# Optimization experiments

Measured on AMD Instinct MI355X. Metric: run time of the kernel, lower is better.

The kernel has to match this reference:

```python
"""Hybrid conditioned decoder trunk: DEPTH post-norm (DeepNorm) layers. In each layer one combined
input projection feeds three parallel causal head groups (RetNet chunkwise retention, HGRN2 gated
linear recurrence with state expansion, Mamba-2 SSD). Their outputs are concatenated and passed
through one output projection. A squared-ReLU MLP follows. Both sub-layers are modulated by the
per-sequence conditioning vector c through adaLN shift/scale/gate.

Inputs:  x (BATCH, SEQ, D_MODEL) f32, c (BATCH, D_MODEL) f32, positions (BATCH, SEQ) int32, params.
Output:  (BATCH, SEQ, D_MODEL)
"""
import math
import jax, jax.numpy as jnp
from jax import lax
import numpy as np

D_MODEL = 2048
BATCH = 4
SEQ = 2048
DEPTH = 4

D_MIX = D_MODEL
RET_HEADS = 4
RET_DIM = D_MIX // 4
RET_HEAD_DIM = RET_DIM // RET_HEADS
RET_CHUNK = 128
ROPE_BASE = 10000.0
HG_HEADS = 4
HG_DIM = D_MIX // 4
HG_HEAD_DIM = HG_DIM // HG_HEADS
HG_CHUNK = 64
M_DIM = D_MIX - RET_DIM - HG_DIM
M_HEAD_DIM = 64
M_HEADS = M_DIM // M_HEAD_DIM
M_GROUPS = 2
M_STATE = 128
M_CONV = 4
M_CHUNK = 128
M_CONV_DIM = M_DIM + 2 * M_GROUPS * M_STATE
D_FF = 4 * D_MODEL
DEEPNORM_ALPHA = (2 * DEPTH) ** 0.25
DEEPNORM_BETA = (8 * DEPTH) ** -0.25
LN_EPS = 1e-5
RMS_EPS = 1e-6
N_ADA = 6
IN_SPLITS = (RET_DIM, RET_DIM, RET_DIM, RET_DIM,
             HG_DIM, HG_DIM, HG_DIM, HG_DIM,
             M_DIM, M_CONV_DIM, M_HEADS)
IN_COLS = 4 * RET_DIM + 4 * HG_DIM + M_DIM + M_CONV_DIM + M_HEADS


def layer_norm(x, g, b):
    xf = x.astype(jnp.float32)
    mu = jnp.mean(xf, axis=-1, keepdims=True)
    var = jnp.mean(jnp.square(xf - mu), axis=-1, keepdims=True)
    return ((xf - mu) * lax.rsqrt(var + LN_EPS) * g + b).astype(x.dtype)


def rms_norm(x):
    xf = x.astype(jnp.float32)
    return xf * lax.rsqrt(jnp.mean(jnp.square(xf), axis=-1, keepdims=True) + RMS_EPS)


def rotary(positions):
    inv_freq = 1.0 / (ROPE_BASE ** jnp.linspace(0.0, 1.0, RET_HEAD_DIM // 2, dtype=jnp.float32))
    ang = positions[..., None].astype(jnp.float32) * inv_freq
    return jnp.cos(ang)[:, :, None, :], jnp.sin(ang)[:, :, None, :]


def apply_rotary(t, cos, sin):
    half = t.shape[-1] // 2
    t1, t2 = t[..., :half], t[..., half:]
    return jnp.concatenate([t1 * cos - t2 * sin, t1 * sin + t2 * cos], axis=-1)


def chunked_scalar_decay(q, k, v, log_a, chunk):
    """S_t = a_t S_{t-1} + k_t v_t^T ; o_t = S_t^T q_t, a_t scalar per head.
    q, k: (B, L, H, N); v: (B, L, H, P); log_a: (B, L, H). Chunkwise (SSD) form."""
    b, l, h, n = q.shape
    p = v.shape[-1]
    nc = l // chunk
    q = q.reshape(b, nc, chunk, h, n)
    k = k.reshape(b, nc, chunk, h, n)
    v = v.reshape(b, nc, chunk, h, p)
    cum = jnp.cumsum(log_a.astype(jnp.float32).reshape(b, nc, chunk, h), axis=2)
    mask = jnp.tril(jnp.ones((chunk, chunk), bool))[None, None, :, :, None]
    seg = cum[:, :, :, None, :] - cum[:, :, None, :, :]
    decay = jnp.exp(jnp.where(mask, seg, -jnp.inf))
    scores = jnp.einsum('bcihn,bcjhn->bcijh', q, k) * decay
    y_intra = jnp.einsum('bcijh,bcjhp->bcihp', scores, v)
    k_end = k * jnp.exp(cum[:, :, -1:, :] - cum)[..., None]
    states = jnp.einsum('bcjhn,bcjhp->bchnp', k_end, v)
    chunk_decay = jnp.exp(cum[:, :, -1, :])

    def step(s, inp):
        st, dc = inp
        return dc[..., None, None] * s + st, s

    s0 = jnp.zeros((b, h, n, p), jnp.float32)
    _, s_prev = lax.scan(step, s0, (jnp.moveaxis(states, 1, 0), jnp.moveaxis(chunk_decay, 1, 0)))
    s_prev = jnp.moveaxis(s_prev, 0, 1)
    y_inter = jnp.einsum('bcihn,bchnp->bcihp', q * jnp.exp(cum)[..., None], s_prev)
    return (y_intra + y_inter).reshape(b, l, h, p)


def chunked_vector_decay(q, k, v, log_f, chunk):
    """S_t = diag(f_t) S_{t-1} + k_t v_t^T ; o_t = S_t^T q_t, f_t per key channel.
    q, k, log_f: (B, L, H, K); v: (B, L, H, V). Chunks scanned sequentially, exact intra-chunk decay."""
    b, l, h, dk = q.shape
    dv = v.shape[-1]
    nc = l // chunk

    def to_chunks(t):
        return jnp.moveaxis(t.reshape(b, nc, chunk, *t.shape[2:]), 1, 0)

    mask = jnp.tril(jnp.ones((chunk, chunk), bool))[None, :, :, None, None]

    def step(state, inp):
        qc, kc, vc, gc = inp
        cum = jnp.cumsum(gc, axis=1)
        rel = jnp.exp(jnp.where(mask, cum[:, :, None] - cum[:, None], -jnp.inf))
        scores = jnp.einsum('bihd,bjhd,bijhd->bijh', qc, kc, rel)
        y = (jnp.einsum('bijh,bjhv->bihv', scores, vc)
             + jnp.einsum('bihd,bhdv->bihv', qc * jnp.exp(cum), state))
        total = cum[:, -1]
        state = (jnp.exp(total)[..., None] * state
                 + jnp.einsum('bjhd,bjhv->bhdv', kc * jnp.exp(total[:, None] - cum), vc))
        return state, y

    s0 = jnp.zeros((b, h, dk, dv), jnp.float32)
    _, y = lax.scan(step, s0, (to_chunks(q), to_chunks(k), to_chunks(v),
                               to_chunks(log_f.astype(jnp.float32))))
    return jnp.moveaxis(y, 0, 1).reshape(b, l, h, dv)


def retention(q, k, v, g, positions):
    b, l, _ = q.shape
    q = q.reshape(b, l, RET_HEADS, RET_HEAD_DIM)
    k = k.reshape(b, l, RET_HEADS, RET_HEAD_DIM)
    v = v.reshape(b, l, RET_HEADS, RET_HEAD_DIM)
    cos, sin = rotary(positions)
    q = apply_rotary(q, cos, sin)
    k = apply_rotary(k, cos, sin) * (RET_HEAD_DIM ** -0.5)
    log_gamma = jnp.log(1.0 - jnp.exp2(-5.0 - jnp.arange(RET_HEADS, dtype=jnp.float32)))
    log_a = jnp.broadcast_to(log_gamma, (b, l, RET_HEADS))
    o = rms_norm(chunked_scalar_decay(q, k, v, log_a, RET_CHUNK))
    return jax.nn.silu(g.astype(jnp.float32)) * o.reshape(b, l, RET_DIM)


def hgrn2(q, f_raw, i, g, lb, norm_w):
    b, l, _ = q.shape
    f = lb + (1.0 - lb) * jax.nn.sigmoid(f_raw.astype(jnp.float32))
    log_f = jnp.log(f)
    k = 1.0 - f
    shp = (b, l, HG_HEADS, HG_HEAD_DIM)
    o = chunked_vector_decay(q.reshape(shp), k.reshape(shp), i.reshape(shp), log_f.reshape(shp), HG_CHUNK)
    o = rms_norm(o).reshape(b, l, HG_DIM) * norm_w
    return o * jax.nn.silu(g.astype(jnp.float32))


def causal_conv(u, w, bias):
    out = lax.conv_general_dilated(u, w.astype(u.dtype)[:, None, :], window_strides=(1,),
                                   padding=[(M_CONV - 1, 0)],
                                   dimension_numbers=('NWC', 'WIO', 'NWC'),
                                   feature_group_count=u.shape[-1])
    return out + bias


def mamba2(z, xbc, dt_raw, conv_w, conv_b, dt_bias, a_log, d_skip, norm_w):
    b, l, _ = z.shape
    xbc = jax.nn.silu(causal_conv(xbc, conv_w, conv_b))
    xs, bm, cm = jnp.split(xbc, [M_DIM, M_DIM + M_GROUPS * M_STATE], axis=-1)
    xs = xs.reshape(b, l, M_HEADS, M_HEAD_DIM)
    rep = M_HEADS // M_GROUPS
    bm = jnp.repeat(bm.reshape(b, l, M_GROUPS, M_STATE), rep, axis=2)
    cm = jnp.repeat(cm.reshape(b, l, M_GROUPS, M_STATE), rep, axis=2)
    dt = jax.nn.softplus(dt_raw.astype(jnp.float32) + dt_bias)
    a = -jnp.exp(a_log.astype(jnp.float32))
    y = chunked_scalar_decay(cm, bm, xs * dt[..., None], dt * a, M_CHUNK)
    y = y + xs * d_skip[:, None]
    y = y.reshape(b, l, M_DIM) * jax.nn.silu(z.astype(jnp.float32))
    y = rms_norm(y.reshape(b, l, M_GROUPS, M_DIM // M_GROUPS)).reshape(b, l, M_DIM)
    return y * norm_w


def hybrid_mixer(h, positions, lb, w_in, w_out, hg_norm_w, conv_w, conv_b, dt_bias, a_log, d_skip, m_norm_w):
    proj = h @ w_in
    idx = [int(s) for s in np.cumsum(IN_SPLITS)[:-1]]
    rq, rk, rv, rg, hq, hf, hi, hg, mz, mxbc, mdt = jnp.split(proj, idx, axis=-1)
    o_ret = retention(rq, rk, rv, rg, positions)
    o_hg = hgrn2(hq, hf, hi, hg, lb, hg_norm_w)
    o_m = mamba2(mz, mxbc, mdt, conv_w, conv_b, dt_bias, a_log, d_skip, m_norm_w)
    o = jnp.concatenate([o_ret, o_hg, o_m], axis=-1).astype(h.dtype)
    return o @ w_out


def setup_inputs(seed: int = 0) -> dict:
    key = jax.random.key(seed)
    ks = jax.random.split(key, 20)
    f32 = jnp.float32
    nrm = lambda k, shp, s: jax.random.normal(k, shp, f32) * s
    dt0 = jnp.exp(jax.random.uniform(ks[12], (DEPTH, M_HEADS), f32, math.log(1e-3), math.log(1e-1)))
    return {
        "x": nrm(ks[0], (BATCH, SEQ, D_MODEL), 1.0),
        "c": nrm(ks[1], (BATCH, D_MODEL), 1.0),
        "positions": jnp.tile(jnp.arange(SEQ, dtype=jnp.int32)[None], (BATCH, 1)),
        "lb_logits": nrm(ks[2], (DEPTH, HG_DIM), 0.1),
        "w_in": nrm(ks[3], (DEPTH, D_MODEL, IN_COLS), D_MODEL ** -0.5),
        "w_out": nrm(ks[4], (DEPTH, D_MIX, D_MODEL), D_MIX ** -0.5 * DEEPNORM_BETA),
        "w_ada": nrm(ks[5], (DEPTH, D_MODEL, N_ADA * D_MODEL), 0.3 * D_MODEL ** -0.5),
        "b_ada": nrm(ks[6], (DEPTH, N_ADA * D_MODEL), 0.02),
        "ln_g": 1.0 + nrm(ks[7], (DEPTH, 2, D_MODEL), 0.02),
        "ln_b": nrm(ks[8], (DEPTH, 2, D_MODEL), 0.02),
        "hg_norm_w": 1.0 + nrm(ks[9], (DEPTH, HG_DIM), 0.02),
        "m_conv_w": nrm(ks[10], (DEPTH, M_CONV, M_CONV_DIM), M_CONV ** -0.5),
        "m_conv_b": nrm(ks[11], (DEPTH, M_CONV_DIM), 0.02),
        "m_dt_bias": dt0 + jnp.log(-jnp.expm1(-dt0)),
        "m_a_log": jnp.log(jax.random.uniform(ks[13], (DEPTH, M_HEADS), f32, 1.0, 16.0)),
        "m_d": 1.0 + nrm(ks[14], (DEPTH, M_HEADS), 0.02),
        "m_norm_w": 1.0 + nrm(ks[15], (DEPTH, M_DIM), 0.02),
        "w1": nrm(ks[16], (DEPTH, D_MODEL, D_FF), D_MODEL ** -0.5),
        "w2": nrm(ks[17], (DEPTH, D_FF, D_MODEL), D_FF ** -0.5 * DEEPNORM_BETA),
    }


def reference(x, c, positions, lb_logits, w_in, w_out, w_ada, b_ada, ln_g, ln_b, hg_norm_w,
              m_conv_w, m_conv_b, m_dt_bias, m_a_log, m_d, m_norm_w, w1, w2):
    p = jax.nn.softmax(lb_logits.astype(jnp.float32), axis=0)
    lbs = jnp.cumsum(p, axis=0) - p[0]
    cond = jax.nn.silu(c)
    for l in range(DEPTH):
        ada = (cond @ w_ada[l] + b_ada[l])[:, None, :]
        sh_m, sc_m, g_m, sh_f, sc_f, g_f = jnp.split(ada, N_ADA, axis=-1)
        h = x * (1.0 + sc_m) + sh_m
        y = hybrid_mixer(h, positions, lbs[l], w_in[l], w_out[l], hg_norm_w[l], m_conv_w[l],
                         m_conv_b[l], m_dt_bias[l], m_a_log[l], m_d[l], m_norm_w[l])
        x = layer_norm(DEEPNORM_ALPHA * x + (1.0 + g_m) * y, ln_g[l, 0], ln_b[l, 0])
        h = x * (1.0 + sc_f) + sh_f
        y = jnp.square(jax.nn.relu(h @ w1[l])) @ w2[l]
        x = layer_norm(DEEPNORM_ALPHA * x + (1.0 + g_f) * y, ln_g[l, 1], ln_b[l, 1])
    return x
```

## Files before the change

### kernel.hip

```cpp
#include <hip/hip_runtime.h>
#include <cstdio>
#include <cstdint>
namespace pg8 {
#define PG8_LAS __attribute__((address_space(3)))
typedef unsigned short bf16_t;
typedef short bf16x8 __attribute__((ext_vector_type(8)));
typedef float f32x4 __attribute__((ext_vector_type(4)));
typedef unsigned u32x4 __attribute__((ext_vector_type(4)));
constexpr int BM = 256, BK = 64, HALF = 128, HTB = HALF * BK * 2  , STAGE_BYTES = 8 * HTB, NXCD = 8, WGM = 8;

__host__ __device__ __forceinline__ int lds_byte(int r, int c) { const int st = (r >> 4) * 2 + (c >> 5), rr = r & 15, cc = c & 31, ob = rr * 64 + cc * 2; return st * 1024 + (ob ^ (((ob >> 9) & 1) << 5)); }
__host__ __device__ __forceinline__ void stage_rc(int b, int& R, int& C) { const int st = b / 1024, sb = b % 1024, swz = sb ^ (((sb >> 9) & 1) << 5); R = (st >> 1) * 16 + swz / 64; C = (st & 1) * 32 + (swz % 64) / 2; }
__host__ __device__ __forceinline__ int perm32(int rho) { const int n = rho >> 4, i = rho & 15; return 8 * (i >> 2) + 4 * n + (i & 3); }

struct Unit { int pm, pn; };
struct Gemm { const bf16_t* A; const bf16_t* Bt; int M, N, K; };

struct StaticOrder {
    int nM, nN, nwg, G, c;
    __host__ __device__ void init(int M, int N, int G_, int c_) { nM = M / BM; nN = N / BM; nwg = nM * nN; G = G_; c = c_; }
    __host__ __device__ bool next(int i, Unit& u) const {
        const long L = (long)i * G + c; if (L >= nwg) return false;
        int wgid = (int)L; { const int q = nwg / NXCD, r = nwg % NXCD, xcd = wgid % NXCD, off = wgid / NXCD; wgid = (xcd < r ? xcd * (q + 1) : r * (q + 1) + (xcd - r) * q) + off; }
        const int nig = WGM * nN, gid = wgid / nig, fm = gid * WGM, gsz = (nM - fm) < WGM ? (nM - fm) : WGM;
// ... 157 lines not shown
            PG8_WAIT_L(8); PG8_BAR; PG8_WAIT_L(0); PG8_MMA(0, 0, At, B0); PG8_BAR; PG8_SCHED;
            PG8_LDB(B1, 0, 1); PG8_STAGE(PG8_SB(0, 0), b2, voffB);
            PG8_BAR; PG8_WAIT_L(0); PG8_MMA(0, 1, At, B1); PG8_BAR;
            PG8_LDA(At, 0, 1); PG8_STAGE(PG8_SA(0, 0), a2, voffA);
            PG8_BAR; PG8_WAIT_L(0); PG8_MMA(1, 0, At, B0); PG8_BAR; PG8_SCHED;
            PG8_STAGE(PG8_SB(0, 1), b2 + hstep, voffB);
            PG8_WAIT_V(6); PG8_BAR; PG8_MMA(1, 1, At, B1); PG8_BAR;
            PG8_LDB(B0, 1, 0); PG8_SCHED; PG8_LDA(At, 1, 0); PG8_STAGE(PG8_SA(0, 1), a2 + hstep, voffA);
            PG8_WAIT_L(8); PG8_BAR; PG8_WAIT_L(0); PG8_MMA(0, 0, At, B0); PG8_BAR; PG8_SCHED;
            PG8_LDB(B1, 1, 1); PG8_STAGE(PG8_SB(1, 0), b3, voffB);
            PG8_BAR; PG8_WAIT_L(0); PG8_MMA(0, 1, At, B1); PG8_BAR;
            PG8_LDA(At, 1, 1); PG8_STAGE(PG8_SA(1, 0), a3, voffA);
            PG8_BAR; PG8_WAIT_L(0); PG8_MMA(1, 0, At, B0); PG8_BAR; PG8_SCHED;
            PG8_STAGE(PG8_SB(1, 1), b3 + hstep, voffB);
            PG8_WAIT_V(6); PG8_BAR; PG8_MMA(1, 1, At, B1); PG8_BAR;
            }
        }
        if constexpr (ALIGN_EPI) { if (wr == 0) PG8_BAR; }
        if constexpr (!Epi::AFTER_DRAIN) { E(acc, cur, wr, wc, fr, fq); S.done(cur); }
        if (!has_next) break;
#pragma unroll
        for (int a = 0; a < 2; ++a)
#pragma unroll
            for (int b = 0; b < 2; ++b)
#pragma unroll
                for (int m = 0; m < 4; ++m)
#pragma unroll
                    for (int n = 0; n < 2; ++n) acc[a][b][m][n] = (f32x4){0.f, 0.f, 0.f, 0.f};
        cur = nxt; cA = nA; cB = nB; ++ui;
        if constexpr (ALIGN_EPI) { if (wr == 1) PG8_BAR; }
    }
    PG8_WAIT_V(0);
    if constexpr (!ALIGN_EPI) { if (wr == 0) PG8_BAR; }
    PG8_BAR;
    if constexpr (Epi::AFTER_DRAIN) { E.fused(acc, cur, wr, wc, fr, fq, lds, wid, lane); S.done(cur); }
#undef PG8_SA
#undef PG8_SB
#undef PG8_STAGE
#undef PG8_LDA
#undef PG8_LDB
#undef PG8_MMA
#undef PG8_WAIT_V
#undef PG8_WAIT_L
#undef PG8_BAR
#undef PG8_SCHED
}
}
#ifndef PG8_SP2
#define PG8_SP2 true
#endif
#ifndef PG8_ALIGN
#define PG8_ALIGN true
#endif
#ifndef MIXER_NAIVE
#define MIXER_NAIVE 0
#endif
#ifndef MK_PER_PHASE
#define MK_PER_PHASE 0
#endif

constexpr int NWAVES = 8;
constexpr int BATCH = 4, SEQ = 2048, D = 2048, DEPTH = 4, M = BATCH * SEQ;
constexpr int IN_COLS = 6672, NPROJ = 6912, DFF = 8192, NADA = 6 * D;
constexpr int C_RQ = 0, C_RK = 512, C_RV = 1024, C_RG = 1536, C_HQ = 2048, C_HF = 2560, C_HI = 3072, C_HG = 3584, C_MZ = 4096, C_MX = 5120, C_MB = 6144, C_MC = 6400, C_DT = 6656;
constexpr int MCONV = 1536;
constexpr float LN_EPS = 1e-5f, RMS_EPS = 1e-6f;
constexpr float ALPHA = 1.681792830507429f;
constexpr int PH_PER_LAYER = 9, N_PHASES = 2 + DEPTH * PH_PER_LAYER;

constexpr size_t MiB = 1u << 20;
constexpr size_t WS_CTL = 0, CTL_ZERO_BYTES = 1 * MiB;
constexpr size_t WS_ADA = 1 * MiB, WS_LBS = 2 * MiB, WS_DTRAW = 3 * MiB, WS_COS = 4 * MiB, WS_SIN = 6 * MiB;
constexpr size_t WS_WIN = 8 * MiB, WS_WOUT = 116 * MiB, WS_W1 = 148 * MiB, WS_W2 = 276 * MiB;
constexpr size_t WS_H = 404 * MiB, WS_Y = 436 * MiB, WS_O = 468 * MiB, WS_T = 500 * MiB, WS_X = 564 * MiB, WS_PROJ = 628 * MiB, WS_U = 736 * MiB;
constexpr size_t WS_NQ = 864 * MiB, WS_NK = 904 * MiB, WS_NV = 944 * MiB, WS_NF = 1008 * MiB, WS_NDT = 1024 * MiB, WS_NDA = 1025 * MiB, WS_END = 1026 * MiB;
static_assert(WS_WIN + (size_t)DEPTH * NPROJ * D * 2 <= WS_WOUT && WS_PROJ + (size_t)M * NPROJ * 2 <= WS_U && WS_U + (size_t)M * DFF * 2 <= WS_NQ, "d_ws map");
constexpr size_t WS_STAT = 2 * MiB + 512 * 1024;
constexpr int CW_BAR = 4096;

constexpr int LDSCTL_OFF = 0, MISC_OFF = LDSCTL_OFF + 320, LDSCTL_BYTES = 1024;
constexpr int RING_OFF = LDSCTL_BYTES, RING_BYTES = 146432;
constexpr int LDS_BYTES = 147456;

#define GAS __attribute__((address_space(1)))
#define LAS __attribute__((address_space(3)))
typedef unsigned short bf16;
typedef unsigned v4u __attribute__((ext_vector_type(4)));
typedef unsigned v2u __attribute__((ext_vector_type(2)));
typedef float f32x4 __attribute__((ext_vector_type(4)));
typedef float f32x2 __attribute__((ext_vector_type(2)));
typedef GAS unsigned gu32;
#define RLX_AGENT __ATOMIC_RELAXED, __HIP_MEMORY_SCOPE_AGENT
#define LDS_WAIT() asm volatile("s_waitcnt lgkmcnt(0)" ::: "memory")
#define VM_WAIT() asm volatile("s_waitcnt vmcnt(0)" ::: "memory")
__device__ __forceinline__ unsigned f2bf(float f) { unsigned u = __builtin_bit_cast(unsigned, f); return (u + 0x7fffu + ((u >> 16) & 1u)) >> 16; }
__device__ __forceinline__ unsigned pk2(float lo, float hi) { return f2bf(lo) | (f2bf(hi) << 16); }
__device__ __forceinline__ float bf2f(unsigned short h) { return __builtin_bit_cast(float, (unsigned)h << 16); }
__device__ __forceinline__ float bflo(unsigned w) { return __builtin_bit_cast(float, w << 16); }
__device__ __forceinline__ float bfhi(unsigned w) { return __builtin_bit_cast(float, w & 0xffff0000u); }
__device__ __forceinline__ float sigmoidf_(float x) { return __builtin_amdgcn_rcpf(1.0f + __expf(-x)); }
__device__ __forceinline__ float siluf_(float x) { return x * __builtin_amdgcn_rcpf(1.0f + __expf(-x)); }

#define XB_TMO      128
#define XB_XCNT(j)  (256  + 64 * (j))
#define XB_XSUB(j)  (1280 + 64 * (j))
#define XB_XGEN(j)  (2304 + 64 * (j))
#define XB_TOP      3328
#define XB_TOPGEN   3392
#define XCD_BAR_WORDS 3456
#define XB_SPIN_CAP (1u << 18)
__device__ __forceinline__ unsigned xb_ld(unsigned* p)              { return __hip_atomic_load(p, __ATOMIC_RELAXED, __HIP_MEMORY_SCOPE_AGENT); }
__device__ __forceinline__ unsigned xb_add(unsigned* p, unsigned v) { return __hip_atomic_fetch_add(p, v, __ATOMIC_RELAXED, __HIP_MEMORY_SCOPE_AGENT); }
__device__ __forceinline__ unsigned xb_xcc_id() { return (unsigned)__builtin_amdgcn_s_getreg((3 << 11) | 20) & 0xFu; }
#define XB_SPIN(cond, bar) do { unsigned _sp = 0; while (cond) { __builtin_amdgcn_s_sleep(1); \
    if ((++_sp & 255u) == 0u) { if (xb_ld(&(bar)[XB_TMO])) break; if (_sp > XB_SPIN_CAP) { atomicAdd(&(bar)[XB_TMO], 1u); break; } } } } while (0)
struct XcdBarrier { unsigned* bar; unsigned x; volatile LAS unsigned* st; };
__device__ __forceinline__ XcdBarrier xcd_barrier_post(unsigned* bar, volatile LAS unsigned* st) {
    XcdBarrier b; b.bar = bar; b.x = xb_xcc_id(); b.st = st;
    if (threadIdx.x == 0) (void)xb_add(&bar[XB_XCNT(b.x)], 1u);
    return b;
}
__device__ __forceinline__ void xcd_barrier_complete(unsigned* bar, unsigned x, unsigned& nloc, unsigned& nx) {
    const unsigned G = gridDim.x * gridDim.y * gridDim.z;
    unsigned sum, cnt, mine, sp = 0u;
    for (;;) {
        sum = 0u; cnt = 0u; mine = 0u;
#pragma unroll
        for (unsigned j = 0; j < 16; ++j) { const unsigned c = xb_ld(&bar[XB_XCNT(j)]); sum += c; cnt += (c > 0u) ? 1u : 0u; mine = (j == x) ? c : mine; }
        if (sum == G) break;
        __builtin_amdgcn_s_sleep(1);
        if ((++sp & 255u) == 0u) { if (xb_ld(&bar[XB_TMO])) break; if (sp > XB_SPIN_CAP) { atomicAdd(&bar[XB_TMO], 1u); break; } }
    }
    nloc = mine > 0u ? mine : 1u; nx = cnt > 0u ? cnt : 1u;
}
__device__ __forceinline__ void xcd_barrier(const XcdBarrier& b) {
// ... 452 lines not shown
            for (int tt = 0; tt < 16; ++tt) { const int jj = tg * 32 + hf * 16 + tt;
                const f32x4 x0 = (f32x4){bflo(raw[3 + tt].x), bfhi(raw[3 + tt].x), bflo(raw[3 + tt].y), bfhi(raw[3 + tt].y)};
                const f32x4 a = bias + w0 * x3 + w1 * x2 + w2 * x1 + w3 * x0;
                v2u pk; pk.x = pkf(siluf_(a.x), siluf_(a.y)); pk.y = pkf(siluf_(a.z), siluf_(a.w));
                x3 = x2; x2 = x1; x1 = x0;
                *(LAS v2u*)(dst + jj * dstride) = pk;
                if (half == 0 && v4 >= 32 && v4 < 64) *(GAS v2u*)(qiu + (qoff0 + (unsigned)(hf * 16 + tt) * QIW)) = pk; }
        }
    }
    __syncthreads();
    const int rb = w >> 1, cb0 = (w & 1) * 2;
    f32x16 cbA = zero16(), cbB = zero16();
    if (cb0 <= rb) {
#pragma unroll
        for (int kk = 0; kk < 8; ++kk) { const bf16x8 a = frag_row(Cs, TS, rb * 32, 16 * kk, lane);
            cbA = MFMA32(a, frag_row(Bs, TS, cb0 * 32, 16 * kk, lane), cbA);
            if (cb0 + 1 <= rb) cbB = MFMA32(a, frag_row(Bs, TS, cb0 * 32 + 32, 16 * kk, lane), cbB); }
    }
    __syncthreads();
    for (int hl = 0; hl < 4; ++hl) {
        const int head = head0 + hl; const float dsk = (hl == 0) ? dskv[0] : (hl == 1) ? dskv[1] : (hl == 2) ? dskv[2] : dskv[3];
#pragma unroll
        for (int t = 0; t < 2; ++t) { const int cb = cb0 + t, j = cb * 32 + (lane & 31); const float cj = cumS[hl * 128 + j], dj = dtS[hl * 128 + j];
#pragma unroll
            for (int r = 0; r < 16; ++r) { const int i = rb * 32 + crow(r, lane >> 5); const float a = t ? cbB[r] : cbA[r];
                float v = (cb <= rb && i >= j) ? a * __expf(cumS[hl * 128 + i] - cj) * dj : 0.f; if (i == j) v += dsk;
                *(LAS unsigned short*)(Cs + i * TS + 2 * j) = bf1(v); } }
        __syncthreads();
        {
            const int pb = w & 1; f32x16 acc = zero16();
            for (int kk = 0; kk < 2 * (rb + 1); ++kk) acc = MFMA32(frag_tr(Xs, XS, 16 * kk, hl * 64 + pb * 32, lane), frag_row(Cs, TS, rb * 32, 16 * kk, lane), acc);
            st_acc4(WSB(WS_Y) + (row0 + rb * 32 + (lane & 31)) * 2048 + 1024 + head * 64 + pb * 32 + 4 * (lane >> 5), acc);
        }
        {
            const int pb = w >> 2, nb = w & 3; f32x16 acc = zero16();
#pragma unroll
            for (int kk = 0; kk < 8; ++kk) { const bf16x8 a = frag_tr(Xs, XS, 16 * kk, hl * 64 + pb * 32, lane);
                const LAS float* wp = wS + hl * 128 + 16 * kk + 8 * (lane >> 5); const f32x4 w0 = *(const LAS f32x4*)wp, w1 = *(const LAS f32x4*)(wp + 4);
                float x[8]; const v4u aw = __builtin_bit_cast(v4u, a); unpack8(aw, x);
                x[0] *= w0.x; x[1] *= w0.y; x[2] *= w0.z; x[3] *= w0.w; x[4] *= w1.x; x[5] *= w1.y; x[6] *= w1.z; x[7] *= w1.w;
                const v4u sw = pack8(x);
                acc = MFMA32(frag_tr(Bs, TS, 16 * kk, nb * 32, lane), __builtin_bit_cast(bf16x8, sw), acc); }
            st_acc4(WSB(WS_SLM) + (((size_t)b * 16 + head) * 16 + c) * 8192 + (pb * 32 + (lane & 31)) * 128 + nb * 32 + 4 * (lane >> 5), acc);
        }
        __syncthreads();
    }
}
__device__ __forceinline__ void mixer_pre(Frame& F, int l, int flags) {
    if (flags == 0 || (flags & 1)) for (int u = blockIdx.x; u < 256; u += F.G) pre_mamba_unit(F, l, u);
    if (flags == 0 || (flags & 2)) for (int u = blockIdx.x; u < 256; u += F.G) pre_ret_unit(F, u);
    if (flags == 0 || (flags & 4)) for (int u = blockIdx.x; u < 512; u += F.G) pre_hg_unit(F, l, u);
}

template <int MODE> __device__ __forceinline__ void lp_load(const GAS bf16* qb, const GAS bf16* yb, const GAS float* rsb, size_t rowb, int lane, bf16x8 (&A)[8], v2u (&yv)[4], float& rs) {
    const GAS bf16* qp = qb + (rowb + (lane & 31)) * QIW;
#pragma unroll
    for (int kk = 0; kk < 8; ++kk) A[kk] = *(const GAS bf16x8*)(qp + 16 * kk);
    const GAS bf16* yp = yb + (rowb + (lane & 31)) * 2048;
#pragma unroll
    for (int g = 0; g < 4; ++g) yv[g] = *(const GAS v2u*)(yp + 8 * g);
    if (MODE == 2) rs = rsb[rowb + (lane & 31)];
}
template <int MODE> __device__ __forceinline__ void loop_unit(Frame& F, int uu) {
    constexpr int NC = (MODE == 1) ? 32 : 16, CL = (MODE == 1) ? 64 : 128, PW = (MODE == 2) ? 64 : 128, RB = CL / 32, NT = 2 * RB;
    const int tid = F.tid, lane = F.lane, w = F.wave;
    int ps, hd, b;
    if (MODE == 2) { ps = uu & 1; hd = (uu >> 1) & 15; b = uu >> 5; } else { ps = uu & 3; hd = (uu >> 2) & 3; b = uu >> 4; }
    const int bh = (MODE == 2) ? b * 16 + hd : b * 4 + hd, p0 = ps * 32;
    const GAS bf16* SL = (MODE == 0) ? WSB(WS_SLR) : (MODE == 1) ? WSB(WS_SLH) : WSB(WS_SLM);
    const int qcol = (MODE == 0) ? hd * 128 : (MODE == 1) ? 512 + hd * 128 : 1024 + (hd >> 3) * 128;
    const int ycol = (MODE == 0) ? hd * 128 + p0 : (MODE == 1) ? 512 + hd * 128 + p0 : 1024 + hd * 64 + p0;
    const float gam = 1.0f - exp2f(-5.0f - (float)hd), l2g = log2f(gam), g128 = exp2f(128.f * l2g);
    LAS unsigned char* SP = F.lds + RING_OFF;
    const int p = tid >> 4, n8 = tid & 15;
    const GAS bf16* qb = WSB(WS_QI) + qcol + 8 * (lane >> 5);
    const GAS bf16* yb = WSB(WS_Y) + ycol + 4 * (lane >> 5);
    const GAS float* rsb = WSF(WS_RS) + (size_t)bh * SEQ - (size_t)b * SEQ;
    float S[8];
#pragma unroll
    for (int e = 0; e < 8; ++e) S[e] = 0.f;
    for (int pass = 0; pass < NC / 16; ++pass) {
#pragma unroll
        for (int hf = 0; hf < 2; ++hf) {
            v4u lw[8]; f32x4 dv[8][2]; float dsc[8];
#pragma unroll
            for (int cl = 0; cl < 8; ++cl) { const int c = pass * 16 + hf * 8 + cl;
                lw[cl] = *(const GAS v4u*)(SL + ((size_t)(bh * NC + c) * PW + p0 + p) * 128 + 8 * n8);
                if (MODE == 1) { const GAS float* dp = WSF(WS_DECH) + (size_t)(bh * NC + c) * 128 + 8 * n8; dv[cl][0] = *(const GAS f32x4*)dp; dv[cl][1] = *(const GAS f32x4*)(dp + 4); }
                if (MODE == 2) dsc[cl] = WSF(WS_CD)[bh * 16 + c]; }
#pragma unroll
            for (int cl = 0; cl < 8; ++cl) {
                *(LAS v4u*)(SP + (hf * 8 + cl) * 8704 + p * TS + 16 * n8) = pack8(S);
                float loc[8]; unpack8(lw[cl], loc);
                if (MODE == 1) { S[0] = S[0] * dv[cl][0].x + loc[0]; S[1] = S[1] * dv[cl][0].y + loc[1]; S[2] = S[2] * dv[cl][0].z + loc[2]; S[3] = S[3] * dv[cl][0].w + loc[3];
                    S[4] = S[4] * dv[cl][1].x + loc[4]; S[5] = S[5] * dv[cl][1].y + loc[5]; S[6] = S[6] * dv[cl][1].z + loc[6]; S[7] = S[7] * dv[cl][1].w + loc[7]; }
                else { const float dec = (MODE == 0) ? g128 : dsc[cl];
#pragma unroll
                    for (int e = 0; e < 8; ++e) S[e] = S[e] * dec + loc[e]; } }
            asm volatile("" ::: "memory");
        }
        __syncthreads();
        {
            bf16x8 A0[8], A1[8], Bf[8]; v2u y0[4], y1[4]; float r0 = 1.f, r1 = 1.f;
            lp_load<MODE>(qb, yb, rsb, (size_t)b * SEQ + (size_t)(pass * 16 + w) * CL, lane, A0, y0, r0);
#pragma unroll
            for (int t = 0; t < NT; ++t) {
                const int cl = w + 8 * (t / RB), rb = t % RB, c = pass * 16 + cl;
                const size_t rowb = (size_t)b * SEQ + (size_t)c * CL + rb * 32;
                if (t + 1 < NT) { const int cl2 = w + 8 * ((t + 1) / RB), rb2 = (t + 1) % RB; const size_t rowb2 = (size_t)b * SEQ + (size_t)(pass * 16 + cl2) * CL + rb2 * 32;
                    if (t & 1) lp_load<MODE>(qb, yb, rsb, rowb2, lane, A0, y0, r0); else lp_load<MODE>(qb, yb, rsb, rowb2, lane, A1, y1, r1); }
                asm volatile("" ::: "memory");
                if (rb == 0) {
#pragma unroll
                    for (int kk = 0; kk < 8; ++kk) Bf[kk] = frag_row(SP + cl * 8704, TS, 0, 16 * kk, lane); }
                f32x16 acc = zero16();
#pragma unroll
                for (int kk = 0; kk < 8; ++kk) acc = MFMA32(Bf[kk], (t & 1) ? A1[kk] : A0[kk], acc);
                float sc = 1.f;
                if (MODE == 0) sc = exp2f((float)(rb * 32 + (lane & 31) + 1) * l2g);
                if (MODE == 2) sc = (t & 1) ? r1 : r0;
                GAS bf16* yp = WSB(WS_Y) + (rowb + (lane & 31)) * 2048 + ycol + 4 * (lane >> 5);
#pragma unroll
                for (int g = 0; g < 4; ++g) { const v2u yy = (t & 1) ? y1[g] : y0[g]; v2u o;
                    o.x = pkf(bflo(yy.x) + sc * acc[4 * g], bfhi(yy.x) + sc * acc[4 * g + 1]); o.y = pkf(bflo(yy.y) + sc * acc[4 * g + 2], bfhi(yy.y) + sc * acc[4 * g + 3]);
                    *(GAS v2u*)(yp + 8 * g) = o; }
                asm volatile("" ::: "memory");
            }
        }
        __syncthreads();
    }
}
__device__ __forceinline__ void mixer_loop(Frame& F) {
    for (int u = blockIdx.x; u < 256; u += F.G) {
        if (u < 64) loop_unit<0>(F, u);
        else if (u < 128) loop_unit<1>(F, u - 64);
        else loop_unit<2>(F, u - 128);
    }
}
__device__ __forceinline__ float softplusf_(float x) { return fmaxf(x, 0.f) + log1pf(__expf(-fabsf(x))); }
__device__ __forceinline__ void npre_rows(Frame& F, int l) {
    const int gw = F.vcu * NWAVES + F.wave, NGW = F.G * NWAVES, lane = F.lane;
    for (int row = gw; row < M; row += NGW) {
        const int t = row & (SEQ - 1);
        const GAS bf16* pr = WSB(WS_PROJ) + (size_t)row * NPROJ;
        GAS float* nq = WSF(WS_NQ) + (size_t)row * 1280; GAS float* nk = WSF(WS_NK) + (size_t)row * 1280; GAS float* nv = WSF(WS_NV) + (size_t)row * 2048;
        const float cs = WSF(WS_COS)[(size_t)row * 64 + lane], sn = WSF(WS_SIN)[(size_t)row * 64 + lane];
#pragma unroll
        for (int h = 0; h < 4; ++h) {
            const float q1 = bf2f(pr[C_RQ + h * 128 + lane]), q2 = bf2f(pr[C_RQ + h * 128 + 64 + lane]);
            const float k1 = bf2f(pr[C_RK + h * 128 + lane]) * 0.08838834764831845f, k2 = bf2f(pr[C_RK + h * 128 + 64 + lane]) * 0.08838834764831845f;
            nq[h * 128 + lane] = q1 * cs - q2 * sn; nq[h * 128 + 64 + lane] = q1 * sn + q2 * cs;
            nk[h * 128 + lane] = k1 * cs - k2 * sn; nk[h * 128 + 64 + lane] = k1 * sn + k2 * cs;
        }
#pragma unroll
        for (int j = 0; j < 8; ++j) { const int c = lane + 64 * j; nv[c] = bf2f(pr[C_RV + c]);
            const float lb = WSF(WS_LBS)[l * 512 + c], sg = sigmoidf_(bf2f(pr[C_HF + c])), f = lb + (1.f - lb) * sg;
            WSF(WS_NF)[(size_t)row * 512 + c] = f; nk[512 + c] = (1.f - lb) * (1.f - sg); nq[512 + c] = bf2f(pr[C_HQ + c]); nv[512 + c] = bf2f(pr[C_HI + c]); }
        for (int j = 0; j < 24; ++j) { const int ch = lane + 64 * j; float acc = INF(I_CONVB)[l * MCONV + ch];
#pragma unroll
            for (int k = 0; k < 4; ++k) { const int tt = t - 3 + k; if (tt >= 0) acc += INF(I_CONVW)[(l * 4 + k) * MCONV + ch] * bf2f(WSB(WS_PROJ)[(size_t)(row - 3 + k) * NPROJ + C_MX + ch]); }
            const float a = siluf_(acc);
            if (ch < 1024) nv[1024 + ch] = a; else if (ch < 1280) nk[1024 + ch - 1024] = a; else nq[1024 + ch - 1280] = a; }
        if (lane < 16) { const float dt = softplusf_(WSF(WS_DTRAW)[(size_t)row * 16 + lane] + INF(I_DTB)[l * 16 + lane]);
            WSF(WS_NDT)[(size_t)row * 16 + lane] = dt; WSF(WS_NDA)[(size_t)row * 16 + lane] = __expf(-__expf(INF(I_ALOG)[l * 16 + lane]) * dt); }
    }
}
template <int MODE> __device__ __forceinline__ void nscan(Frame& F, int l, int b, int hd, int half) {
    const int lane = F.lane;
    LAS float* kS = (LAS float*)(F.lds + RING_OFF + F.wave * 12288); LAS float* qS = kS + 1024; LAS float* fS = kS + 2048;
    const int kb = (MODE == 0) ? hd * 128 : (MODE == 1) ? 512 + hd * 128 : 1024 + (hd >> 3) * 128;
    const int vc = (MODE == 0) ? hd * 128 + half * 64 + lane : (MODE == 1) ? 512 + hd * 128 + half * 64 + lane : 1024 + hd * 64 + lane;
    const float gamma = 1.0f - exp2f(-5.0f - (float)hd);
    const float dsk = (MODE == 2) ? INF(I_MD)[l * 16 + hd] : 0.f;
    float S[128];
#pragma unroll
    for (int n = 0; n < 128; ++n) S[n] = 0.f;
    for (int t0 = 0; t0 < SEQ; t0 += 8) {
        const size_t row0 = (size_t)b * SEQ + t0;
// ... 27 lines not shown
__device__ __forceinline__ void nloop(Frame& F, int l) {
    const int gw = blockIdx.x * NWAVES + F.wave, NGW = F.G * NWAVES;
    const int stride = NGW >= 128 ? NGW / 128 : 1;
    for (int u = 0; u < 128; ++u) {
        if ((u * stride) % NGW != gw) continue;
        if (u < 32) nscan<0>(F, l, u >> 3, (u >> 1) & 3, u & 1);
        else if (u < 64) { const int v = u - 32; nscan<1>(F, l, v >> 3, (v >> 1) & 3, v & 1); }
        else { const int v = u - 64; nscan<2>(F, l, v >> 4, v & 15, 0); }
    }
}
__device__ __forceinline__ void post_rows(Frame& F, int l) {
    const int gw = F.vcu * NWAVES + F.wave, NGW = F.G * NWAVES, lane = F.lane;
    const GAS float* hgw = INF(I_HGNW) + l * 512 + 8 * lane; const GAS float* mnw = INF(I_MNW) + l * 1024 + 8 * lane;
    const GAS bf16* Yb = WSB(WS_Y); const GAS bf16* Pb = WSB(WS_PROJ); GAS bf16* Ob = WSB(WS_O);
    float wv[3][8];
    { const f32x4 a = *(const GAS f32x4*)hgw, b4 = *(const GAS f32x4*)(hgw + 4), c4 = *(const GAS f32x4*)mnw, d4 = *(const GAS f32x4*)(mnw + 4), e4 = *(const GAS f32x4*)(mnw + 512), f4 = *(const GAS f32x4*)(mnw + 516);
      wv[0][0] = a.x; wv[0][1] = a.y; wv[0][2] = a.z; wv[0][3] = a.w; wv[0][4] = b4.x; wv[0][5] = b4.y; wv[0][6] = b4.z; wv[0][7] = b4.w;
      wv[1][0] = c4.x; wv[1][1] = c4.y; wv[1][2] = c4.z; wv[1][3] = c4.w; wv[1][4] = d4.x; wv[1][5] = d4.y; wv[1][6] = d4.z; wv[1][7] = d4.w;
      wv[2][0] = e4.x; wv[2][1] = e4.y; wv[2][2] = e4.z; wv[2][3] = e4.w; wv[2][4] = f4.x; wv[2][5] = f4.y; wv[2][6] = f4.z; wv[2][7] = f4.w; }
    for (int row = gw; row < M; row += NGW) {
        const GAS bf16* yr = Yb + (size_t)row * 2048 + 8 * lane; const GAS bf16* pr = Pb + (size_t)row * NPROJ + 8 * lane; GAS bf16* orow = Ob + (size_t)row * 2048 + 8 * lane;
        v4u yw[4], gq[4];
#pragma unroll
        for (int j = 0; j < 4; ++j) yw[j] = *(const GAS v4u*)(yr + 512 * j);
        gq[0] = *(const GAS v4u*)(pr + C_RG); gq[1] = *(const GAS v4u*)(pr + C_HG); gq[2] = *(const GAS v4u*)(pr + C_MZ); gq[3] = *(const GAS v4u*)(pr + C_MZ + 512);
#pragma unroll
        for (int j = 0; j < 4; ++j) {
            float y[8], g[8], o[8]; unpack8(yw[j], y); unpack8(gq[j], g);
            if (j < 2) {
                float ss = 0.f;
#pragma unroll
                for (int e = 0; e < 8; ++e) ss += y[e] * y[e];
                ss = grp16_sum(ss);
                const float r = 1.f / sqrtf(ss * (1.f / 128.f) + RMS_EPS);
#pragma unroll
                for (int e = 0; e < 8; ++e) o[e] = y[e] * r * (j == 1 ? wv[0][e] : 1.f) * siluf_(g[e]);
            } else {
                float ss = 0.f;
#pragma unroll
                for (int e = 0; e < 8; ++e) { y[e] = y[e] * siluf_(g[e]); ss += y[e] * y[e]; }
                ss = wave_sum(ss);
                const float r = 1.f / sqrtf(ss * (1.f / 512.f) + RMS_EPS);
#pragma unroll
                for (int e = 0; e < 8; ++e) o[e] = y[e] * r * wv[j - 1][e];
            }
            *(GAS v4u*)(orow + 512 * j) = pack8(o);
        }
    }
}

struct Args { const void* in[19]; float* out; unsigned char* ws; int ph_lo, ph_hi, flags, pad; };
__global__ void __launch_bounds__(NWAVES * 64, 2) hymba_fwd(Args args) {
    extern __shared__ __attribute__((aligned(16))) unsigned char lds[];
    asm volatile("s_nop 0\ns_nop 0\ns_nop 0\ns_nop 0\ns_nop 0\ns_nop 0\ns_nop 0\ns_nop 0\ns_nop 0\ns_nop 0\ns_nop 0\ns_nop 0\ns_nop 0\ns_nop 0\ns_nop 0\ns_nop 0\ns_nop 0\ns_nop 0\ns_nop 0\ns_nop 0\ns_nop 0\ns_nop 0\ns_nop 0\ns_nop 0\n" ::: );
    Frame F;
    F.lds = (LAS unsigned char*)lds;
    F.MISC = (volatile LAS unsigned*)(F.lds + MISC_OFF);
    F.tid = threadIdx.x; F.lane = F.tid & 63; F.wave = __builtin_amdgcn_readfirstlane(F.tid >> 6);
    F.G = gridDim.x; { const int bx = blockIdx.x; F.vcu = (F.G % 8 == 0) ? (bx % 8) * (F.G / 8) + bx / 8 : bx; }
    F.ws = (GAS unsigned char*)args.ws;
    F.ctl = (gu32*)(args.ws + WS_CTL);
    for (int u = F.tid; u < LDSCTL_BYTES / 4; u += NWAVES * 64) ((LAS unsigned*)(F.lds + LDSCTL_OFF))[u] = 0u;
    __syncthreads();
    if (F.tid == 0) {
#pragma unroll
        for (int i = 0; i < 19; ++i) ((LAS unsigned long long*)(F.lds + PTAB_OFF))[i] = (unsigned long long)args.in[i];
        ((LAS unsigned long long*)(F.lds + PTAB_OFF))[19] = (unsigned long long)args.out;
        ((LAS unsigned long long*)(F.lds + PTAB_OFF))[20] = (unsigned long long)args.ws;
    }
    __syncthreads();
    const int lo = args.ph_lo, hi = args.ph_hi;
    XcdBarrier bar; bar.bar = (unsigned*)(F.ctl + CW_BAR); bar.x = 0; bar.st = nullptr;
    if (hi - lo > 1) bar = xcd_barrier_post((unsigned*)(F.ctl + CW_BAR), F.MISC + 8);
    int ph = 0;
#define PHASE_BEGIN if (ph >= lo && ph < hi) { { int t_; asm volatile("v_mov_b32 %0, %1" : "=v"(t_) : "v"((int)threadIdx.x)); F.tid = t_; F.lane = t_ & 63; F.wave = __builtin_amdgcn_readfirstlane(t_ >> 6); }
#define PHASE_END   if (ph + 1 < hi) xcd_barrier(bar); } ++ph;

    PHASE_BEGIN
#ifndef X_NO_PRO
 p0_prologue(F);
#endif
 PHASE_END
    PHASE_BEGIN
#ifndef X_NO_LN
 mod_rows(F, INF(I_X), WSF(WS_ADA), 1, 0);
#endif
 PHASE_END
    for (int l = 0; l < DEPTH; ++l) {
        const GAS float* ada_l = WSF(WS_ADA) + (size_t)l * BATCH * NADA;
        PHASE_BEGIN
#ifndef X_NO_GIN
{
            pg8::Gemm g{(const pg8::bf16_t*)WSB(WS_H), (const pg8::bf16_t*)(WSB(WS_WIN) + (size_t)l * NPROJ * D), M, NPROJ, D}; pg8::StaticOrder S; S.init(M, NPROJ, F.G, (int)blockIdx.x);
            pg8::EpiProj E{F.lds + PTAB_OFF, WS_PROJ, WS_DTRAW, NPROJ, C_DT / 256};
            pg8::gemm_phase<pg8::EpiProj, pg8::StaticOrder, PG8_ALIGN, PG8_SP2>(F.lds + RING_OFF, g, S, E);
            constexpr int NU = (M / 256) * (NPROJ / 256); const int full = NU / F.G, rem = NU % F.G;
            if (l + 1 < DEPTH) { if (rem != 0 && (int)blockIdx.x >= rem) convert_next_in_out(F, l + 1, (int)blockIdx.x - rem, F.G - rem); else if (rem == 0) convert_next_in_out(F, l + 1, (int)blockIdx.x, F.G); }
            (void)full;
        }
#endif
 PHASE_END
        PHASE_BEGIN
#if MIXER_NAIVE
 npre_rows(F, l);
#else
 mixer_pre(F, l, args.flags);
#endif
 PHASE_END
        PHASE_BEGIN
#if MIXER_NAIVE
 nloop(F, l);
#else
#ifndef X_NO_LOOP
 mixer_loop(F);
#endif
#endif
 PHASE_END
        PHASE_BEGIN
#ifndef X_NO_POST
 post_rows(F, l);
#endif
 PHASE_END
        PHASE_BEGIN
#ifndef X_NO_GOUT
{
            pg8::Gemm g{(const pg8::bf16_t*)WSB(WS_O), (const pg8::bf16_t*)(WSB(WS_WOUT) + (size_t)l * D * D), M, D, D}; pg8::StaticOrder S; S.init(M, D, F.G, (int)blockIdx.x);
            pg8::EpiRes E{F.lds + PTAB_OFF, WS_T, WS_ADA + ((size_t)l * BATCH * NADA + 2 * D) * 4, WS_STAT, D, NADA, l == 0 ? -1 : l * 2 - 1, ALPHA, (size_t)0};
            pg8::gemm_phase<pg8::EpiRes, pg8::StaticOrder, PG8_ALIGN, PG8_SP2>(F.lds + RING_OFF, g, S, E);
        }
#endif
 PHASE_END
        PHASE_BEGIN
#ifndef X_NO_LN
 ln_rows(F, WSB(WS_T), (const GAS float*)nullptr, INF(I_LNG) + (size_t)(l * 2 + 0) * D, INF(I_LNB) + (size_t)(l * 2 + 0) * D, WSF(WS_X), WSF(WS_STAT), ada_l, 4, 3, true);
#endif
 PHASE_END
        PHASE_BEGIN
#ifndef X_NO_G1
{
            pg8::Gemm g{(const pg8::bf16_t*)WSB(WS_H), (const pg8::bf16_t*)(WSB(WS_W1) + (size_t)l * DFF * D), M, DFF, D}; pg8::StaticOrder S; S.init(M, DFF, F.G, (int)blockIdx.x);
            pg8::EpiRelu2 E{F.lds + PTAB_OFF, WS_U, DFF};
            pg8::gemm_phase<pg8::EpiRelu2, pg8::StaticOrder, PG8_ALIGN, PG8_SP2>(F.lds + RING_OFF, g, S, E);
        }
#endif
 PHASE_END
        PHASE_BEGIN
#ifndef X_NO_G2
{
            pg8::Gemm g{(const pg8::bf16_t*)WSB(WS_U), (const pg8::bf16_t*)(WSB(WS_W2) + (size_t)l * D * DFF), M, D, DFF}; pg8::StaticOrder S; S.init(M, D, F.G, (int)blockIdx.x);
            pg8::EpiRes E{F.lds + PTAB_OFF, WS_T, WS_ADA + ((size_t)l * BATCH * NADA + 5 * D) * 4, WS_STAT, D, NADA, l * 2, ALPHA, (l == DEPTH - 1) ? (size_t)WS_X : (size_t)0};
            pg8::gemm_phase<pg8::EpiRes, pg8::StaticOrder, PG8_ALIGN, PG8_SP2>(F.lds + RING_OFF, g, S, E);
        }
#endif
 PHASE_END
        PHASE_BEGIN
#ifndef X_NO_LN
 ln_rows(F, WSB(WS_T), (l == DEPTH - 1) ? (const GAS float*)WSF(WS_X) : (const GAS float*)nullptr, INF(I_LNG) + (size_t)(l * 2 + 1) * D, INF(I_LNB) + (size_t)(l * 2 + 1) * D, (GAS float*)ptab_get(F, I_OUT), WSF(WS_STAT), ada_l + (size_t)BATCH * NADA, 1, 0, l < DEPTH - 1);
#endif
 PHASE_END
    }
#undef PHASE_BEGIN
#undef PHASE_END
}

extern "C" void kernel_launch(void* const* d_in, const int* in_sizes, int n_in, void* d_out, int out_size, void* d_ws, size_t ws_size, hipStream_t stream) {
    static int grid = 0;
    if (grid == 0) {
        if (n_in != 19 || in_sizes[0] != M * D || out_size != M * D || ws_size < WS_END) { fprintf(stderr, "kernel_launch: unexpected shapes (n_in %d, in0 %d, out %d, ws %zu)\n", n_in, n_in > 0 ? in_sizes[0] : -1, out_size, ws_size); grid = -1; return; }
        int dev = 0, cus = 0, per_cu = 0;
        if (hipGetDevice(&dev) != hipSuccess || hipDeviceGetAttribute(&cus, hipDeviceAttributeMultiprocessorCount, dev) != hipSuccess) { grid = -1; return; }
        if (hipFuncSetAttribute((const void*)hymba_fwd, hipFuncAttributeMaxDynamicSharedMemorySize, LDS_BYTES) != hipSuccess) { fprintf(stderr, "kernel_launch: hipFuncSetAttribute failed\n"); grid = -1; return; }
        if (hipOccupancyMaxActiveBlocksPerMultiprocessor(&per_cu, (const void*)hymba_fwd, NWAVES * 64, LDS_BYTES) != hipSuccess || per_cu < 1)
// ... 30 lines not shown
```

Before: 4.009 ms.

## Stage mixer loop Q and Y tiles through LDS for coalesced global access

The inter-chunk loop now fetches Q rows and Y rows with full-row coalesced 16-byte loads, stages them through per-wave LDS buffers, and writes Y back from LDS with coalesced stores. Before, each lane did strided per-row fragment loads and 8-byte scattered stores. Chunks are now processed 8 per pass, one chunk per wave, and the LDS ring grows to hold the staging buffers. The larger LDS footprint may reduce occupancy, and the extra LDS round trips and waits add latency. The change also removes a leading s_nop padding block and adds a disabled MIXER_V2 path.

Result: no change. 3.950 ms, median of 2 (-1.5%).

```diff
diff --git a/kernel.hip b/kernel.hip
--- a/kernel.hip
+++ b/kernel.hip
@@ -233,6 +233,9 @@
 #ifndef PG8_ALIGN
 #define PG8_ALIGN true
 #endif
+#ifndef MIXER_V2
+#define MIXER_V2 0
+#endif
 #ifndef MIXER_NAIVE
 #define MIXER_NAIVE 0
 #endif
@@ -260,8 +263,8 @@
 constexpr int CW_BAR = 4096;
 
 constexpr int LDSCTL_OFF = 0, MISC_OFF = LDSCTL_OFF + 320, LDSCTL_BYTES = 1024;
-constexpr int RING_OFF = LDSCTL_BYTES, RING_BYTES = 146432;
-constexpr int LDS_BYTES = 147456;
+constexpr int RING_OFF = LDSCTL_BYTES, RING_BYTES = 162816;
+constexpr int LDS_BYTES = 163840;
 
 #define GAS __attribute__((address_space(1)))
 #define LAS __attribute__((address_space(3)))
@@ -820,18 +823,18 @@
     if (flags == 0 || (flags & 4)) for (int u = blockIdx.x; u < 512; u += F.G) pre_hg_unit(F, l, u);
 }
 
-template <int MODE> __device__ __forceinline__ void lp_load(const GAS bf16* qb, const GAS bf16* yb, const GAS float* rsb, size_t rowb, int lane, bf16x8 (&A)[8], v2u (&yv)[4], float& rs) {
-    const GAS bf16* qp = qb + (rowb + (lane & 31)) * QIW;
-#pragma unroll
-    for (int kk = 0; kk < 8; ++kk) A[kk] = *(const GAS bf16x8*)(qp + 16 * kk);
-    const GAS bf16* yp = yb + (rowb + (lane & 31)) * 2048;
-#pragma unroll
-    for (int g = 0; g < 4; ++g) yv[g] = *(const GAS v2u*)(yp + 8 * g);
-    if (MODE == 2) rs = rsb[rowb + (lane & 31)];
+struct LTile { v4u q[8]; v4u y[2]; float rs; };
+constexpr int YP = 80;
+template <int MODE> __device__ __forceinline__ void lp_fetch(LTile& T, const GAS bf16* qrow, const GAS bf16* yrow, const GAS float* rsb, size_t rowb, int lane) {
+#pragma unroll
+    for (int k = 0; k < 8; ++k) T.q[k] = *(const GAS v4u*)(qrow + (size_t)(4 * k + (lane >> 4)) * QIW + 8 * (lane & 15));
+#pragma unroll
+    for (int k = 0; k < 2; ++k) T.y[k] = *(const GAS v4u*)(yrow + (size_t)(16 * k + (lane >> 2)) * 2048 + 8 * (lane & 3));
+    if (MODE == 2) T.rs = rsb[rowb + (lane & 31)];
 }
 template <int MODE> __device__ __forceinline__ void loop_unit(Frame& F, int uu) {
-    constexpr int NC = (MODE == 1) ? 32 : 16, CL = (MODE == 1) ? 64 : 128, PW = (MODE == 2) ? 64 : 128, RB = CL / 32, NT = 2 * RB;
-    const int tid = F.tid, lane = F.lane, w = F.wave;
+    constexpr int NC = (MODE == 1) ? 32 : 16, CL = (MODE == 1) ? 64 : 128, PW = (MODE == 2) ? 64 : 128, RB = CL / 32, PC = 8;
+    const int tid = F.tid, lane = F.lane, w = F.wave, hi = lane >> 5, li = lane & 31;
     int ps, hd, b;
     if (MODE == 2) { ps = uu & 1; hd = (uu >> 1) & 15; b = uu >> 5; } else { ps = uu & 3; hd = (uu >> 2) & 3; b = uu >> 4; }
     const int bh = (MODE == 2) ? b * 16 + hd : b * 4 + hd, p0 = ps * 32;
@@ -840,58 +843,62 @@
     const int ycol = (MODE == 0) ? hd * 128 + p0 : (MODE == 1) ? 512 + hd * 128 + p0 : 1024 + hd * 64 + p0;
     const float gam = 1.0f - exp2f(-5.0f - (float)hd), l2g = log2f(gam), g128 = exp2f(128.f * l2g);
     LAS unsigned char* SP = F.lds + RING_OFF;
+    LAS unsigned char* Qst = SP + PC * 8704 + w * 8704;
+    LAS unsigned char* Yst = SP + 2 * PC * 8704 + w * (32 * YP);
     const int p = tid >> 4, n8 = tid & 15;
-    const GAS bf16* qb = WSB(WS_QI) + qcol + 8 * (lane >> 5);
-    const GAS bf16* yb = WSB(WS_Y) + ycol + 4 * (lane >> 5);
     const GAS float* rsb = WSF(WS_RS) + (size_t)bh * SEQ - (size_t)b * SEQ;
     float S[8];
 #pragma unroll
     for (int e = 0; e < 8; ++e) S[e] = 0.f;
-    for (int pass = 0; pass < NC / 16; ++pass) {
-#pragma unroll
-        for (int hf = 0; hf < 2; ++hf) {
+    for (int pass = 0; pass < NC / PC; ++pass) {
+        {
             v4u lw[8]; f32x4 dv[8][2]; float dsc[8];
 #pragma unroll
-            for (int cl = 0; cl < 8; ++cl) { const int c = pass * 16 + hf * 8 + cl;
+            for (int cl = 0; cl < 8; ++cl) { const int c = pass * PC + cl;
                 lw[cl] = *(const GAS v4u*)(SL + ((size_t)(bh * NC + c) * PW + p0 + p) * 128 + 8 * n8);
                 if (MODE == 1) { const GAS float* dp = WSF(WS_DECH) + (size_t)(bh * NC + c) * 128 + 8 * n8; dv[cl][0] = *(const GAS f32x4*)dp; dv[cl][1] = *(const GAS f32x4*)(dp + 4); }
                 if (MODE == 2) dsc[cl] = WSF(WS_CD)[bh * 16 + c]; }
 #pragma unroll
             for (int cl = 0; cl < 8; ++cl) {
-                *(LAS v4u*)(SP + (hf * 8 + cl) * 8704 + p * TS + 16 * n8) = pack8(S);
+                *(LAS v4u*)(SP + cl * 8704 + p * TS + 16 * n8) = pack8(S);
                 float loc[8]; unpack8(lw[cl], loc);
                 if (MODE == 1) { S[0] = S[0] * dv[cl][0].x + loc[0]; S[1] = S[1] * dv[cl][0].y + loc[1]; S[2] = S[2] * dv[cl][0].z + loc[2]; S[3] = S[3] * dv[cl][0].w + loc[3];
                     S[4] = S[4] * dv[cl][1].x + loc[4]; S[5] = S[5] * dv[cl][1].y + loc[5]; S[6] = S[6] * dv[cl][1].z + loc[6]; S[7] = S[7] * dv[cl][1].w + loc[7]; }
                 else { const float dec = (MODE == 0) ? g128 : dsc[cl];
 #pragma unroll
                     for (int e = 0; e < 8; ++e) S[e] = S[e] * dec + loc[e]; } }
-            asm volatile("" ::: "memory");
         }
         __syncthreads();
         {
-            bf16x8 A0[8], A1[8], Bf[8]; v2u y0[4], y1[4]; float r0 = 1.f, r1 = 1.f;
-            lp_load<MODE>(qb, yb, rsb, (size_t)b * SEQ + (size_t)(pass * 16 + w) * CL, lane, A0, y0, r0);
-#pragma unroll
-            for (int t = 0; t < NT; ++t) {
-                const int cl = w + 8 * (t / RB), rb = t % RB, c = pass * 16 + cl;
-                const size_t rowb = (size_t)b * SEQ + (size_t)c * CL + rb * 32;
-                if (t + 1 < NT) { const int cl2 = w + 8 * ((t + 1) / RB), rb2 = (t + 1) % RB; const size_t rowb2 = (size_t)b * SEQ + (size_t)(pass * 16 + cl2) * CL + rb2 * 32;
-                    if (t & 1) lp_load<MODE>(qb, yb, rsb, rowb2, lane, A0, y0, r0); else lp_load<MODE>(qb, yb, rsb, rowb2, lane, A1, y1, r1); }
+            const int c = pass * PC + w;
+            const size_t rowc = (size_t)b * SEQ + (size_t)c * CL;
+            const GAS bf16* qb = WSB(WS_QI) + rowc * QIW + qcol; GAS bf16* yb = WSB(WS_Y) + rowc * 2048 + ycol;
+            LTile T0, T1;
+            lp_fetch<MODE>(T0, qb, yb, rsb, rowc, lane);
+#pragma unroll
+            for (int rb = 0; rb < RB; ++rb) {
+                if (rb + 1 < RB) { if (rb & 1) lp_fetch<MODE>(T0, qb + (size_t)(rb + 1) * 32 * QIW, yb + (size_t)(rb + 1) * 32 * 2048, rsb, rowc + (rb + 1) * 32, lane);
+                                   else lp_fetch<MODE>(T1, qb + (size_t)(rb + 1) * 32 * QIW, yb + (size_t)(rb + 1) * 32 * 2048, rsb, rowc + (rb + 1) * 32, lane); }
                 asm volatile("" ::: "memory");
-                if (rb == 0) {
-#pragma unroll
-                    for (int kk = 0; kk < 8; ++kk) Bf[kk] = frag_row(SP + cl * 8704, TS, 0, 16 * kk, lane); }
+#pragma unroll
+                for (int k = 0; k < 8; ++k) *(LAS v4u*)(Qst + (4 * k + (lane >> 4)) * TS + 16 * (lane & 15)) = (rb & 1) ? T1.q[k] : T0.q[k];
+#pragma unroll
+                for (int k = 0; k < 2; ++k) *(LAS v4u*)(Yst + (16 * k + (lane >> 2)) * YP + 16 * (lane & 3)) = (rb & 1) ? T1.y[k] : T0.y[k];
+                LDS_WAIT(); asm volatile("" ::: "memory");
                 f32x16 acc = zero16();
 #pragma unroll
-                for (int kk = 0; kk < 8; ++kk) acc = MFMA32(Bf[kk], (t & 1) ? A1[kk] : A0[kk], acc);
+                for (int kk = 0; kk < 8; ++kk) acc = MFMA32(frag_row(SP + w * 8704, TS, 0, 16 * kk, lane), frag_row(Qst, TS, 0, 16 * kk, lane), acc);
                 float sc = 1.f;
-                if (MODE == 0) sc = exp2f((float)(rb * 32 + (lane & 31) + 1) * l2g);
-                if (MODE == 2) sc = (t & 1) ? r1 : r0;
-                GAS bf16* yp = WSB(WS_Y) + (rowb + (lane & 31)) * 2048 + ycol + 4 * (lane >> 5);
-#pragma unroll
-                for (int g = 0; g < 4; ++g) { const v2u yy = (t & 1) ? y1[g] : y0[g]; v2u o;
+                if (MODE == 0) sc = exp2f((float)(rb * 32 + li + 1) * l2g);
+                if (MODE == 2) sc = (rb & 1) ? T1.rs : T0.rs;
+                LAS unsigned char* yl = Yst + li * YP + 8 * hi;
+#pragma unroll
+                for (int g = 0; g < 4; ++g) { const v2u yy = *(const LAS v2u*)(yl + 16 * g); v2u o;
                     o.x = pkf(bflo(yy.x) + sc * acc[4 * g], bfhi(yy.x) + sc * acc[4 * g + 1]); o.y = pkf(bflo(yy.y) + sc * acc[4 * g + 2], bfhi(yy.y) + sc * acc[4 * g + 3]);
-                    *(GAS v2u*)(yp + 8 * g) = o; }
+                    *(LAS v2u*)(yl + 16 * g) = o; }
+                LDS_WAIT(); asm volatile("" ::: "memory");
+#pragma unroll
+                for (int k = 0; k < 2; ++k) *(GAS v4u*)(yb + (size_t)(rb * 32 + 16 * k + (lane >> 2)) * 2048 + 8 * (lane & 3)) = *(const LAS v4u*)(Yst + (16 * k + (lane >> 2)) * YP + 16 * (lane & 3));
                 asm volatile("" ::: "memory");
             }
         }
@@ -1025,7 +1032,6 @@
 struct Args { const void* in[19]; float* out; unsigned char* ws; int ph_lo, ph_hi, flags, pad; };
 __global__ void __launch_bounds__(NWAVES * 64, 2) hymba_fwd(Args args) {
     extern __shared__ __attribute__((aligned(16))) unsigned char lds[];
-    asm volatile("s_nop 0\ns_nop 0\ns_nop 0\ns_nop 0\ns_nop 0\ns_nop 0\ns_nop 0\ns_nop 0\ns_nop 0\ns_nop 0\ns_nop 0\ns_nop 0\ns_nop 0\ns_nop 0\ns_nop 0\ns_nop 0\ns_nop 0\ns_nop 0\ns_nop 0\ns_nop 0\ns_nop 0\ns_nop 0\ns_nop 0\ns_nop 0\n" ::: );
     Frame F;
     F.lds = (LAS unsigned char*)lds;
     F.MISC = (volatile LAS unsigned*)(F.lds + MISC_OFF);
@@ -1083,14 +1089,16 @@
         PHASE_BEGIN
 #if MIXER_NAIVE
  nloop(F, l);
+#elif MIXER_V2
+ mixer_scan(F);
 #else
-#ifndef X_NO_LOOP
  mixer_loop(F);
-#endif
 #endif
  PHASE_END
         PHASE_BEGIN
-#ifndef X_NO_POST
+#if MIXER_V2 && !MIXER_NAIVE
+ mixer_interpost(F, l);
+#else
  post_rows(F, l);
 #endif
  PHASE_END
```
